# Performance work log

Hardware: AMD Instinct MI355X
Metric: run time of the kernel (lower is better)

Reference implementation:

```python
import math
import jax, jax.numpy as jnp
from jax import lax

D_MODEL = 1024
BATCH = 8
SEQ = 4096
DEPTH = 2

GRID_W = 64
CTX_LEN = 256
MIX_WIDTH = 2 * D_MODEL

SSD_WIDTH = D_MODEL
SSD_HEADDIM = 64
SSD_HEADS = SSD_WIDTH // SSD_HEADDIM
SSD_GROUPS = 2
SSD_HPG = SSD_HEADS // SSD_GROUPS
SSD_STATE = 128
SSD_GN = SSD_GROUPS * SSD_STATE
SSD_CONV_DIM = SSD_WIDTH + 2 * SSD_GN
SSD_CONV_K = 5
SSD_CHUNK = 128

GLA_WIDTH = D_MODEL // 2
GLA_HEADS = 4
GLA_DK = GLA_WIDTH // (2 * GLA_HEADS)
GLA_DV = GLA_WIDTH // GLA_HEADS
GLA_RANK = 16
GLA_TAU = 16.0
GLA_CHUNK = 64

S5_WIDTH = D_MODEL // 2
S5_GROUP = 16
S5_GROUPS = S5_WIDTH // S5_GROUP
S5_STATE = 64

IN_SIZES = (SSD_WIDTH, SSD_CONV_DIM, 2 * SSD_HEADS,
            GLA_HEADS * GLA_DK, GLA_HEADS * GLA_DK, GLA_WIDTH, GLA_WIDTH, 2 * GLA_RANK,
            S5_WIDTH, S5_WIDTH)
IN_DIM = sum(IN_SIZES)
EPS = 1e-6


def rmsnorm(x, w):
    xf = x.astype(jnp.float32)
    y = xf * lax.rsqrt(jnp.mean(xf * xf, axis=-1, keepdims=True) + EPS)
    return (y * w.astype(jnp.float32)).astype(x.dtype)


def split_in_proj(p):
    parts, start = [], 0
    for size in IN_SIZES:
        parts.append(p[..., start:start + size])
        start += size
    return parts


def dwconv_centred(x, w, b):
    k, ch = w.shape
    y = lax.conv_general_dilated(x, w[:, None, :].astype(x.dtype), window_strides=(1,),
                                 padding=[(k // 2, k // 2)],
                                 dimension_numbers=("NWC", "WIO", "NWC"),
                                 feature_group_count=ch)
    return y + b.astype(x.dtype)


def to_col_major(u, rows):
    bsz, length, d = u.shape
    return u.reshape(bsz, rows, GRID_W, d).transpose(0, 2, 1, 3).reshape(bsz, length, d)


def from_col_major(u, rows):
    bsz, length, d = u.shape
    return u.reshape(bsz, GRID_W, rows, d).transpose(0, 2, 1, 3).reshape(bsz, length, d)


def bidirectional(scan_fwd, scan_bwd, ctx_args, lat_args, h0):
    flip = lambda t: jnp.flip(t, axis=1)
    y_cf, h_cf = scan_fwd(*ctx_args, h0)
    y_lf, _ = scan_fwd(*lat_args, h_cf)
    y_cb, h_cb = scan_bwd(*[flip(t) for t in ctx_args], h0)
    y_lb, _ = scan_bwd(*[flip(t) for t in lat_args], h_cb)
    return y_cf + flip(y_cb), y_lf + flip(y_lb)


def segsum(a):
    t = a.shape[-1]
    cs = jnp.cumsum(a, axis=-1)
    diff = cs[..., :, None] - cs[..., None, :]
    return jnp.where(jnp.tril(jnp.ones((t, t), bool)), diff, -jnp.inf)


def ssd_scan(x, da, bm, cm, h0):
    bsz, length, g, r, p = x.shape
    n = bm.shape[-1]
    nc = length // SSD_CHUNK
    x = x.reshape(bsz, nc, SSD_CHUNK, g, r, p)
    bm = bm.reshape(bsz, nc, SSD_CHUNK, g, n)
    cm = cm.reshape(bsz, nc, SSD_CHUNK, g, n)
    da = da.reshape(bsz, nc, SSD_CHUNK, g, r).transpose(0, 3, 4, 1, 2)
    acs = jnp.cumsum(da, axis=-1)
    decay = jnp.exp(segsum(da))
    cb = jnp.einsum("bclgn,bcsgn->bgcls", cm, bm)
    y_diag = jnp.einsum("bgrcls,bcsgrp->bclgrp", cb[:, :, None] * decay, x)
    decay_states = jnp.exp(acs[..., -1:] - acs)
    states = jnp.einsum("bclgn,bgrcl,bclgrp->bcgrpn", bm, decay_states, x)

    def step(h, inp):
        dec, st = inp
        return h * dec[..., None, None] + st, h

    h_fin, h_prev = lax.scan(step, h0, (jnp.exp(acs[..., -1]).transpose(3, 0, 1, 2),
                                        states.transpose(1, 0, 2, 3, 4, 5)))
    y_off = jnp.einsum("bclgn,cbgrpn,bgrcl->bclgrp", cm, h_prev, jnp.exp(acs))
    return (y_diag + y_off).reshape(bsz, length, g, r, p), h_fin


def gla_scan(q, k, v, g, s0):
    bsz, length, h, dk = q.shape
    dv = v.shape[-1]
    nc = length // GLA_CHUNK
    q = q.reshape(bsz, nc, GLA_CHUNK, h, dk)
    k = k.reshape(bsz, nc, GLA_CHUNK, h, dk)
    v = v.reshape(bsz, nc, GLA_CHUNK, h, dv)
    b = jnp.cumsum(g.reshape(bsz, nc, GLA_CHUNK, h, dk), axis=2)
    b_last = b[:, :, -1]
    qe = q * jnp.exp(b)
    ke = k * jnp.exp(-b)
    kd = k * jnp.exp(b_last[:, :, None] - b)
    lower = jnp.tril(jnp.ones((GLA_CHUNK, GLA_CHUNK), bool))
    attn = jnp.where(lower, jnp.einsum("bcthd,bcshd->bchts", qe, ke), 0.0)
    o = jnp.einsum("bchts,bcshv->bcthv", attn, v)
    upd = jnp.einsum("bcshd,bcshv->bchdv", kd, v)

    def step(s, inp):
        dec, u = inp
        return s * dec[..., None] + u, s

    s_fin, s_prev = lax.scan(step, s0, (jnp.exp(b_last).transpose(1, 0, 2, 3),
                                        upd.transpose(1, 0, 2, 3, 4)))
    o = o + jnp.einsum("bcthd,cbhdv->bcthv", qe, s_prev)
    return o.reshape(bsz, length, h, dv), s_fin


def s5_scan(bu, h0, lam_bar):
    bu = bu.at[:, 0].add(lam_bar * h0)
    a = jnp.broadcast_to(lam_bar, bu.shape)

    def combine(e1, e2):
        a1, b1 = e1
        a2, b2 = e2
        return a1 * a2, a2 * b1 + b2

    _, h = lax.associative_scan(combine, (a, bu), axis=1)
    return h


def ssd_branch(z_c, xbc_c, dt_c, z_l, xbc_l, dt_l, conv_w, conv_b, a_log, dt_bias, d_skip, norm_w):
    f32 = jnp.float32
    a_neg = -jnp.exp(a_log.astype(f32))

    def prep(xbc, dt):
        bsz, length = xbc.shape[:2]
        xbc = jax.nn.silu(dwconv_centred(xbc, conv_w, conv_b)).astype(f32)
        xs = xbc[..., :SSD_WIDTH].reshape(bsz, length, SSD_GROUPS, SSD_HPG, SSD_HEADDIM)
        bm = xbc[..., SSD_WIDTH:SSD_WIDTH + SSD_GN].reshape(bsz, length, SSD_GROUPS, SSD_STATE)
        cm = xbc[..., SSD_WIDTH + SSD_GN:].reshape(bsz, length, SSD_GROUPS, SSD_STATE)
        dt = jax.nn.softplus(dt.astype(f32).reshape(bsz, length, 2, SSD_HEADS) + dt_bias.astype(f32))
        return xs, bm, cm, dt.reshape(bsz, length, 2, SSD_GROUPS, SSD_HPG)

    def make_scan(d):
        a_d = a_neg[d].reshape(SSD_GROUPS, SSD_HPG)

        def scan_fn(xs, bm, cm, dt, h0):
            dt_d = dt[:, :, d]
            return ssd_scan(xs * dt_d[..., None], dt_d * a_d, bm, cm, h0)
        return scan_fn

    ctx_args = prep(xbc_c, dt_c)
    lat_args = prep(xbc_l, dt_l)
    h0 = jnp.zeros((xbc_c.shape[0], SSD_GROUPS, SSD_HPG, SSD_HEADDIM, SSD_STATE), f32)
    y_c, y_l = bidirectional(make_scan(0), make_scan(1), ctx_args, lat_args, h0)
    dsk = d_skip.astype(f32).reshape(SSD_GROUPS, SSD_HPG, 1)

    def finish(y, xs, z):
        bsz, length = z.shape[:2]
        y = (y + dsk * xs).reshape(bsz, length, SSD_WIDTH) * jax.nn.silu(z.astype(f32))
        y = y.reshape(bsz, length, SSD_GROUPS, SSD_WIDTH // SSD_GROUPS)
        y = y * lax.rsqrt(jnp.mean(y * y, axis=-1, keepdims=True) + EPS)
        return (y.reshape(bsz, length, SSD_WIDTH) * norm_w.astype(f32)).astype(z.dtype)

    return finish(y_c, ctx_args[0], z_c), finish(y_l, lat_args[0], z_l)


def gla_branch(q_c, k_c, v_c, lr_c, gate_c, q_l, k_l, v_l, lr_l, gate_l, w_lr, b_lr, norm_w):
    f32 = jnp.float32

    def prep(q, k, v, lr):
        bsz, length = q.shape[:2]
        q = q.astype(f32).reshape(bsz, length, GLA_HEADS, GLA_DK) * GLA_DK ** -0.5
        k = k.astype(f32).reshape(bsz, length, GLA_HEADS, GLA_DK)
        v = v.astype(f32).reshape(bsz, length, GLA_HEADS, GLA_DV)
        lr = lr.astype(f32).reshape(bsz, length, 2, GLA_RANK)
        logit = jnp.einsum("blxr,xrk->blxk", lr, w_lr.astype(f32)) + b_lr.astype(f32)
        g = jax.nn.log_sigmoid(logit) / GLA_TAU
        return q, k, v, g.reshape(bsz, length, 2, GLA_HEADS, GLA_DK)

    def make_scan(d):
        def scan_fn(q, k, v, g, s0):
            return gla_scan(q, k, v, g[:, :, d], s0)
        return scan_fn

    ctx_args = prep(q_c, k_c, v_c, lr_c)
    lat_args = prep(q_l, k_l, v_l, lr_l)
    s0 = jnp.zeros((q_c.shape[0], GLA_HEADS, GLA_DK, GLA_DV), f32)
    o_c, o_l = bidirectional(make_scan(0), make_scan(1), ctx_args, lat_args, s0)

    def finish(o, gate):
        bsz, length = gate.shape[:2]
        o = o * lax.rsqrt(jnp.mean(o * o, axis=-1, keepdims=True) + EPS) * norm_w.astype(f32)
        return (o.reshape(bsz, length, GLA_WIDTH) * jax.nn.silu(gate.astype(f32))).astype(gate.dtype)

    return finish(o_c, gate_c), finish(o_l, gate_l)


def s5_branch(u_c, gate_c, u_l, gate_l, lam_re, lam_im, log_step, b_re, b_im, c_re, c_im,
              d_skip, glu_w, glu_b):
    f32 = jnp.float32
    bmat = lax.complex(b_re.astype(f32), b_im.astype(f32))

    def make_scan(d):
        lam = lax.complex(lam_re[d].astype(f32), lam_im[d].astype(f32))
        lam_bar = jnp.exp(lam * jnp.exp(log_step[d].astype(f32))[:, None])
        b_bar = ((lam_bar - 1.0) / lam)[..., None] * bmat
        cmat = lax.complex(c_re[d].astype(f32), c_im[d].astype(f32))

        def scan_fn(u, h0):
            bu = jnp.einsum("blgh,gph->blgp", u.astype(jnp.complex64), b_bar)
            h = s5_scan(bu, h0, lam_bar)
            return jnp.einsum("blgp,ghp->blgh", h, cmat).real, h[:, -1]
        return scan_fn

    def prep(u):
        bsz, length = u.shape[:2]
        return (u.astype(f32).reshape(bsz, length, S5_GROUPS, S5_GROUP),)

    ctx_args = prep(u_c)
    lat_args = prep(u_l)
    h0 = jnp.zeros((u_c.shape[0], S5_GROUPS, S5_STATE), jnp.complex64)
    y_c, y_l = bidirectional(make_scan(0), make_scan(1), ctx_args, lat_args, h0)
    dsk = d_skip.astype(f32).reshape(S5_GROUPS, S5_GROUP)

# ... rest of the reference not shown
```

## Files before the change

### kernel.hip

```cpp
#include <hip/hip_runtime.h>
#include <hip/hip_cooperative_groups.h>
#include <cstdio>
namespace cg = cooperative_groups;

typedef unsigned short u16;
using bf16x8 = __attribute__((ext_vector_type(8))) short;
using bf16x4 = __attribute__((ext_vector_type(4))) short;
using f32x4 = __attribute__((ext_vector_type(4))) float;
using f32x16 = __attribute__((ext_vector_type(16))) float;
using u32x4 = __attribute__((ext_vector_type(4))) unsigned;
#define DI __device__ __forceinline__

constexpr int DM = 1024, NLAT = 32768, NCTX = 2048, NTOK = 34816, IND = 5184, MIXW = 2048;
constexpr int C_XBC = 1024, C_BM = 2048, C_CM = 2304, C_DT = 2560, C_Q = 2592, C_K = 2848, C_V = 3104, C_GG = 3616,
              C_LR = 4128, C_U5 = 4160, C_SG = 4672;
constexpr float EPSF = 1e-6f;
constexpr int SMEM_BYTES = 81920;
constexpr int NPHASE = 16;

constexpr size_t WS_P = 0;
constexpr size_t WS_Y = WS_P + (size_t)NTOK * IND * 2;
constexpr size_t WS_WIN = WS_Y + (size_t)NTOK * MIXW * 2;
constexpr size_t WS_WOUT = WS_WIN + (size_t)IND * DM * 2;
constexpr size_t WS_GLU = WS_WOUT + (size_t)DM * MIXW * 2;
// ... 45 lines not shown
  v += DPPF(v, 0.f, 0x112, 0xf);
  v += DPPF(v, 0.f, 0x114, 0xf);
  v += DPPF(v, 0.f, 0x118, 0xf);
  v += DPPF(v, 0.f, 0x142, 0xa);
  v += DPPF(v, 0.f, 0x143, 0xc);
  return v;
}
DI bf16x8 ld8(const u16* p) { return *reinterpret_cast<const bf16x8*>(p); }
DI bf16x8 ld44(const u16* p0, const u16* p1) {
  bf16x4 a = *reinterpret_cast<const bf16x4*>(p0), b = *reinterpret_cast<const bf16x4*>(p1);
  return __builtin_shufflevector(a, b, 0, 1, 2, 3, 4, 5, 6, 7);
}
DI bf16x8 packacc(const f32x4& a, const f32x4& b) {
  uint4 u; u.x = pack2(a[0], a[1]); u.y = pack2(a[2], a[3]); u.z = pack2(b[0], b[1]); u.w = pack2(b[2], b[3]);
  return __builtin_bit_cast(bf16x8, u);
}

__device__ void phase_prep(const Params& p, unsigned char* smem) {
  float* sc = (float*)smem;
  float* red = sc + 9 * 1024;
  const int tid = opaque_tid();
  float* modb = (float*)(p.ws + WS_MOD);
  bool filled = false;
  for (int it = blockIdx.x; it < 96 + 128; it += gridDim.x) {
    if (it < 96) {
      if (!filled) {
        for (int idx = tid; idx < 9216; idx += 256) {
          int r = idx >> 10, k = idx & 1023;
          float v = r < 8 ? p.in[opq(1)][r * 1024 + k] : p.in[opq(3)][k];
          sc[idx] = siluf(v);
        }
        filled = true;
        __syncthreads();
      }
      const int l = it / 48, j0 = (it % 48) * 64, kg = tid >> 6, jj = tid & 63;
      float a[9];
#pragma unroll
      for (int r = 0; r < 9; ++r) a[r] = 0.f;
      const float* W = p.in[opq(5)] + (size_t)l * 1024 * 3072 + j0 + jj;
      for (int k = kg * 256; k < kg * 256 + 256; ++k) {
        float wv = W[(size_t)k * 3072];
#pragma unroll
        for (int r = 0; r < 9; ++r) a[r] += sc[r * 1024 + k] * wv;
      }
#pragma unroll
      for (int r = 0; r < 9; ++r) red[(kg * 9 + r) * 64 + jj] = a[r];
      __syncthreads();
      for (int idx = tid; idx < 576; idx += 256) {
        int r = idx >> 6, j = idx & 63;
        float s = red[(0 * 9 + r) * 64 + j] + red[(1 * 9 + r) * 64 + j] + red[(2 * 9 + r) * 64 + j] + red[(3 * 9 + r) * 64 + j];
        modb[(l * 9 + r) * 3072 + j0 + j] = s + p.in[opq(6)][l * 3072 + j0 + j];
      }
      __syncthreads();
    } else {
      const int q = it - 96, l = q >> 6, d = (q >> 5) & 1, g = q & 31;
      unsigned char* base = p.ws + WS_S5C + (size_t)q * 8704;
      u16* BbarM = (u16*)base;
      u16* CmT = (u16*)(base + 4096);
      float* lamb = (float*)(base + 8192);
      const float st = expf(p.in[opq(20)][(l * 2 + d) * 32 + g]);
      for (int idx = tid; idx < 1024; idx += 256) {
        const int pp = idx >> 4, hh = idx & 15;
        const int li = ((l * 2 + d) * 32 + g) * 64 + pp;
        const float lre = p.in[opq(18)][li], lim = p.in[opq(19)][li];
        const float a = lre * st, bb = lim * st;
        const float ea = expf(a), sn = sinf(bb), cs = cosf(bb), s2 = sinf(0.5f * bb);
        const float lbre = ea * cs, lbim = ea * sn;
        const float nre = expm1f(a) * cs - 2.f * s2 * s2, nim = lbim;
        const float den = lre * lre + lim * lim;
        const float cre = (nre * lre + nim * lim) / den, cim = (nim * lre - nre * lim) / den;
        const int bi = ((l * 32 + g) * 64 + pp) * 16 + hh;
        const float bre = p.in[opq(21)][bi], bim = p.in[opq(22)][bi];
        BbarM[(2 * pp) * 16 + hh] = f2bf(cre * bre - cim * bim);
        BbarM[(2 * pp + 1) * 16 + hh] = f2bf(cre * bim + cim * bre);
        const int cidx = (((l * 2 + d) * 32 + g) * 16 + hh) * 64 + pp;
        CmT[hh * 128 + 2 * pp] = f2bf(p.in[opq(23)][cidx]);
        CmT[hh * 128 + 2 * pp + 1] = f2bf(-p.in[opq(24)][cidx]);
        if (hh == 0) { lamb[2 * pp] = lbre; lamb[2 * pp + 1] = lbim; }
      }
    }
  }
}

__device__ void phase_pre(const Params& p, int l, unsigned char* smem) {
  const int tid = opaque_tid(), lane = tid & 63, w = tid >> 6;
  const float* hl = l == 0 ? p.in[opq(0)] : p.out;
  const float* hc = l == 0 ? p.in[opq(2)] : (const float*)(p.ws + WS_HCTX);
  const float* nw = p.in[opq(4)] + l * 1024;
  const float* modb = (const float*)(p.ws + WS_MOD) + l * 9 * 3072;
  u16* U = (u16*)(p.ws + WS_Y);
  const bool cm = (l & 1);
  for (int r = blockIdx.x * 4 + w; r < NTOK; r += gridDim.x * 4) {
    const float* src; const float* mrow;
    if (r < NLAT) {
      int b = r >> 12, sp = r & 4095;
      int s = cm ? (((sp & 63) << 6) | (sp >> 6)) : sp;
      src = hl + ((size_t)(b * 4096 + s)) * 1024; mrow = modb + b * 3072;
    } else { src = hc + (size_t)(r - NLAT) * 1024; mrow = modb + 8 * 3072; }
    float4 v[4]; float ss = 0.f;
#pragma unroll
    for (int q = 0; q < 4; ++q) {
      v[q] = *reinterpret_cast<const float4*>(src + lane * 4 + q * 256);
      ss += v[q].x * v[q].x + v[q].y * v[q].y + v[q].z * v[q].z + v[q].w * v[q].w;
    }
#pragma unroll
    for (int o = 32; o > 0; o >>= 1) ss += __shfl_xor(ss, o);
    const float rs = rsqrtf(ss * (1.f / 1024.f) + EPSF);
#pragma unroll
    for (int q = 0; q < 4; ++q) {
      const int col = lane * 4 + q * 256;
      float4 n4 = *reinterpret_cast<const float4*>(nw + col);
      float4 sh = *reinterpret_cast<const float4*>(mrow + col);
      float4 s4 = *reinterpret_cast<const float4*>(mrow + 1024 + col);
      float u0 = v[q].x * rs * n4.x * (1.f + s4.x) + sh.x;
      float u1 = v[q].y * rs * n4.y * (1.f + s4.y) + sh.y;
      float u2 = v[q].z * rs * n4.z * (1.f + s4.z) + sh.z;
      float u3 = v[q].w * rs * n4.w * (1.f + s4.w) + sh.w;
      uint2 o; o.x = pack2(u0, u1); o.y = pack2(u2, u3);
      *reinterpret_cast<uint2*>(U + (size_t)r * 1024 + col) = o;
    }
  }
  float* tile = (float*)smem;
  for (int t = blockIdx.x; t < 1296 + 512 + 128; t += gridDim.x) {
    const float* src; int sld, k0, n0, kind; u16* dst; int dld;
    if (t < 1296) { kind = 0; k0 = (t / 81) * 64; n0 = (t % 81) * 64; src = p.in[opq(7)] + (size_t)l * 1024 * IND; sld = IND; dst = (u16*)(p.ws + WS_WIN); dld = 1024; }
    else if (t < 1808) { int q = t - 1296; kind = 1; k0 = (q / 16) * 64; n0 = (q % 16) * 64; src = p.in[opq(8)] + (size_t)l * 2048 * 1024; sld = 1024; dst = (u16*)(p.ws + WS_WOUT); dld = 2048; }
    else { int q = t - 1808; kind = 2; k0 = (q / 16) * 64; n0 = (q % 16) * 64; src = p.in[opq(26)] + (size_t)l * 512 * 1024; sld = 1024; dst = (u16*)(p.ws + WS_GLU); dld = 512; }
    __syncthreads();
#pragma unroll
    for (int rr = 0; rr < 4; ++rr) {
      int i = (tid >> 4) + 16 * rr, j = (tid & 15) * 4;
      float4 v = *reinterpret_cast<const float4*>(src + (size_t)(k0 + i) * sld + n0 + j);
      if (kind == 1 && k0 + i < 1024) { float s = p.in[opq(14)][l * 1024 + k0 + i]; v.x *= s; v.y *= s; v.z *= s; v.w *= s; }
      tile[i * 65 + j] = v.x; tile[i * 65 + j + 1] = v.y; tile[i * 65 + j + 2] = v.z; tile[i * 65 + j + 3] = v.w;
    }
    __syncthreads();
#pragma unroll
    for (int rr = 0; rr < 2; ++rr) {
      int n = (tid >> 3) + 32 * rr, i0 = (tid & 7) * 8;
      uint4 o;
      o.x = pack2(tile[(i0 + 0) * 65 + n], tile[(i0 + 1) * 65 + n]);
      o.y = pack2(tile[(i0 + 2) * 65 + n], tile[(i0 + 3) * 65 + n]);
      o.z = pack2(tile[(i0 + 4) * 65 + n], tile[(i0 + 5) * 65 + n]);
      o.w = pack2(tile[(i0 + 6) * 65 + n], tile[(i0 + 7) * 65 + n]);
      int drow = n0 + n;
      if (kind == 2) { int o_ = n0 + n, half = o_ >> 9, rem = o_ & 511; drow = (rem >> 6) * 128 + ((rem & 63) >> 4) * 32 + half * 16 + (rem & 15); }
      *reinterpret_cast<uint4*>(dst + (size_t)drow * dld + k0 + i0) = o;
    }
  }
}

template <int BN, int MODE>
__device__ void gemm_tile(const Params& p, int l, const u16* __restrict__ A, int lda, const u16* __restrict__ Bt, int ldb,
                          int K, int m0, int n0, unsigned char* smem) {
  constexpr int WN = BN / 2, NF = WN / 16, NBL = BN * 8 / 256;
  u16* As = (u16*)smem;
  u16* Bs = As + 128 * 64;
  const int tid = opaque_tid(), lane = tid & 63, w = tid >> 6, wr = w >> 1, wc = w & 1, fr = lane & 15, fq = lane >> 4;
  f32x4 acc[4][NF];
#pragma unroll
  for (int m = 0; m < 4; ++m)
#pragma unroll
    for (int n = 0; n < NF; ++n) acc[m][n] = f32x4{0.f, 0.f, 0.f, 0.f};
  constexpr int STAGE = (128 + BN) * 64;
  const int nk = K / 64;
#define GLDS(OFF, KT) do { const int k0_ = (KT) * 64; \
    _Pragma("unroll") for (int i = 0; i < 4; ++i) { const int id = tid + 256 * i, row = id >> 3, c = (id & 7) ^ ((id >> 4) & 7); \
      __builtin_amdgcn_global_load_lds((const unsigned*)(A + (size_t)(m0 + row) * lda + k0_ + c * 8), (unsigned*)(As + (OFF) + id * 8), 16, 0, 0); } \
    _Pragma("unroll") for (int i = 0; i < NBL; ++i) { const int id = tid + 256 * i, row = id >> 3, c = (id & 7) ^ ((id >> 4) & 7); \
      __builtin_amdgcn_global_load_lds((const unsigned*)(Bt + (size_t)(n0 + row) * ldb + k0_ + c * 8), (unsigned*)(Bs + (OFF) + id * 8), 16, 0, 0); } } while (0)
#define COMPUTE(OFF) do { \
    _Pragma("unroll") for (int kk = 0; kk < 2; ++kk) { \
      bf16x8 af[4], bfr[NF]; \
      _Pragma("unroll") for (int m = 0; m < 4; ++m) af[m] = ld8(As + (OFF) + (wr * 64 + m * 16 + fr) * 64 + (((kk * 4 + fq) ^ (fr >> 1)) * 8)); \
      _Pragma("unroll") for (int n = 0; n < NF; ++n) bfr[n] = ld8(Bs + (OFF) + (wc * WN + n * 16 + fr) * 64 + (((kk * 4 + fq) ^ (fr >> 1)) * 8)); \
      __builtin_amdgcn_s_setprio(1); \
      _Pragma("unroll") for (int m = 0; m < 4; ++m) \
        _Pragma("unroll") for (int n = 0; n < NF; ++n) acc[m][n] = mfma16(bfr[n], af[m], acc[m][n]);     \
      __builtin_amdgcn_s_setprio(0); } } while (0)
  float f0[4], f1[4];
  if constexpr (MODE == 2) {
    const float* rsb = (const float*)(p.ws + WS_RS);
#pragma unroll
    for (int m = 0; m < 4; ++m) {
      const float2 r2 = *reinterpret_cast<const float2*>(rsb + (size_t)(m0 + wr * 64 + m * 16 + fr) * 2);
      f0[m] = r2.x * rcpf(r2.y); f1[m] = r2.y;
    }
  }
  __syncthreads();
  GLDS(0, 0);
  asm volatile("s_waitcnt vmcnt(0)" ::: "memory");
  __syncthreads();
  for (int kt = 0; kt < nk; ++kt) {
    const int cur = (kt & 1) * STAGE, nxt = STAGE - cur;
    if (kt + 1 < nk) GLDS(nxt, kt + 1);
    COMPUTE(cur);
    if constexpr (MODE == 2) {
      if (kt == 7 || kt == 15) {
#pragma unroll
        for (int m = 0; m < 4; ++m)
#pragma unroll
          for (int n = 0; n < NF; ++n)
#pragma unroll
            for (int j = 0; j < 4; ++j) acc[m][n][j] *= (kt == 7) ? f0[m] : f1[m];
      }
    }
    asm volatile("s_waitcnt vmcnt(0)" ::: "memory");
    __syncthreads();
  }
#define GLOAD(x)
#define LSTORE(x)
#undef GLOAD
#undef LSTORE
#undef COMPUTE
  if constexpr (MODE == 0) {
    u16* P = (u16*)(p.ws + WS_P);
    constexpr int SLD = WN + 8;
    u16* stg = (u16*)smem + w * 16 * SLD;
    constexpr int CPR = WN / 8;
    __syncthreads();
#pragma unroll
    for (int m = 0; m < 4; ++m) {
      wave_lds_sync();
#pragma unroll
      for (int n = 0; n < NF; ++n) {
        uint2 o; o.x = pack2(acc[m][n][0], acc[m][n][1]); o.y = pack2(acc[m][n][2], acc[m][n][3]);
        *reinterpret_cast<uint2*>(stg + fr * SLD + n * 16 + fq * 4) = o;
      }
      wave_lds_sync();
      for (int id = lane; id < 16 * CPR; id += 64) {
        int row = id / CPR, ch = id % CPR;
        uint4 v = *reinterpret_cast<const uint4*>(stg + row * SLD + ch * 8);
        *reinterpret_cast<uint4*>(P + (size_t)(m0 + wr * 64 + m * 16 + row) * IND + n0 + wc * WN + ch * 8) = v;
      }
    }
  } else if constexpr (MODE == 1) {
    const u16* P = (const u16*)(p.ws + WS_P);
    u16* Y = (u16*)(p.ws + WS_Y);
    const float* gb = p.in[opq(27)] + l * 1024;
    const int tn = n0 >> 7;
#pragma unroll
    for (int q = 0; q < 2; ++q) {
      const int oc = tn * 64 + (wc * 2 + q) * 16 + fq * 4;
      const f32x4 b0 = *reinterpret_cast<const f32x4*>(gb + oc), b1 = *reinterpret_cast<const f32x4*>(gb + 512 + oc);
#pragma unroll
      for (int m = 0; m < 4; ++m) {
        const size_t row = (size_t)(m0 + wr * 64 + m * 16 + fr);
        const uint2 sgv = *reinterpret_cast<const uint2*>(P + row * IND + C_SG + oc);
        const float sg[4] = {bflo(sgv.x), bfhi(sgv.x), bflo(sgv.y), bfhi(sgv.y)};
        float y[4];
#pragma unroll
        for (int j = 0; j < 4; ++j) {
          const float val = acc[m][2 * q][j] + b0[j], gt = acc[m][2 * q + 1][j] + b1[j];
          y[j] = val * rcpf(1.f + __expf(-gt)) * siluf(sg[j]);
        }
        uint2 o; o.x = pack2(y[0], y[1]); o.y = pack2(y[2], y[3]);
        *reinterpret_cast<uint2*>(Y + row * MIXW + 1536 + oc) = o;
      }
    }
  } else {
    const float* modb = (const float*)(p.ws + WS_MOD) + l * 9 * 3072;
    const bool cm = (l & 1);
    const float* hs = l == 0 ? p.in[opq(0)] : p.out;
    float* stg = (float*)smem + w * (16 * 68);
    __syncthreads();
#pragma unroll
    for (int m = 0; m < 4; ++m) {
#pragma unroll
      for (int n = 0; n < NF; ++n) *reinterpret_cast<f32x4*>(stg + fr * 68 + n * 16 + fq * 4) = acc[m][n];
      wave_lds_sync();
#pragma unroll
      for (int k = 0; k < 4; ++k) {
        const int id = lane + 64 * k, rowi = id >> 4, ch = id & 15;
        const f32x4 a = *reinterpret_cast<const f32x4*>(stg + rowi * 68 + ch * 4);
        const int r = m0 + wr * 64 + m * 16 + rowi, col = n0 + wc * WN + ch * 4;
        const float* src; float* dst; const float* gt;
        if (r < NLAT) {
          const int b = r >> 12, sp = r & 4095;
          const int sq = cm ? (((sp & 63) << 6) | (sp >> 6)) : sp;
          const size_t idx = ((size_t)(b * 4096 + sq)) * 1024 + col;
          src = hs + idx; dst = p.out + idx; gt = modb + b * 3072 + 2048 + col;
        } else {
          const size_t idx = (size_t)(r - NLAT) * 1024 + col;
          src = p.in[opq(2)] + idx; dst = (float*)(p.ws + WS_HCTX) + idx; gt = modb + 8 * 3072 + 2048 + col;
        }
        const f32x4 h = *reinterpret_cast<const f32x4*>(src), gv = *reinterpret_cast<const f32x4*>(gt);
        f32x4 o;
        o[0] = h[0] + gv[0] * a[0]; o[1] = h[1] + gv[1] * a[1]; o[2] = h[2] + gv[2] * a[2]; o[3] = h[3] + gv[3] * a[3];
        *reinterpret_cast<f32x4*>(dst) = o;
      }
      wave_lds_sync();
    }
  }
  __syncthreads();
}

__device__ void phase_conv(const Params& p, int l) {
  u16* P = (u16*)(p.ws + WS_P);
  const float* cw = p.in[opq(9)] + (size_t)l * 5 * 1536;
  const float* cb = p.in[opq(10)] + l * 1536;
  const int tid = opaque_tid(), cq = tid & 7, sgi = tid >> 3;
  for (int it = blockIdx.x; it < 768; it += gridDim.x) {
    const bool isctx = it >= 384;
    const int q = isctx ? it - 384 : it, b = q / 48, cgp = q % 48;
    const int L = isctx ? 256 : 4096, seg = L / 32, rowbase = isctx ? NLAT + b * 256 : b * 4096;
    const int ch = cgp * 32 + cq * 4;
    float4 wk[5];
#pragma unroll
    for (int k = 0; k < 5; ++k) wk[k] = *reinterpret_cast<const float4*>(cw + k * 1536 + ch);
    const float4 bias = *reinterpret_cast<const float4*>(cb + ch);
    u16* rp = P + (size_t)rowbase * IND + C_XBC + ch;
    const int a = sgi * seg;
    auto ld = [&](int sp) -> float4 {
      float4 r = make_float4(0.f, 0.f, 0.f, 0.f);
      if (sp >= 0 && sp < L) {
        uint2 v = *reinterpret_cast<const uint2*>(rp + (size_t)sp * IND);
        r.x = bflo(v.x); r.y = bfhi(v.x); r.z = bflo(v.y); r.w = bfhi(v.y);
      }
      return r;
    };
    float4 r0 = ld(a - 2), r1 = ld(a - 1), r2 = ld(a), r3 = ld(a + 1);
    const float4 e0 = ld(a + seg), e1 = ld(a + seg + 1);
    __syncthreads();
    auto ldraw = [&](int sp) -> uint2 {
      uint2 v = make_uint2(0u, 0u);
      if (sp < a + seg) v = *reinterpret_cast<const uint2*>(rp + (size_t)sp * IND);
      return v;
    };
    uint2 nraw[8];
#pragma unroll
    for (int j = 0; j < 8; ++j) nraw[j] = ldraw(a + 2 + j);
    for (int t0 = a; t0 < a + seg; t0 += 8) {
      uint2 cur[8];
#pragma unroll
      for (int j = 0; j < 8; ++j) cur[j] = nraw[j];
      if (t0 + 8 < a + seg) {
#pragma unroll
        for (int j = 0; j < 8; ++j) nraw[j] = ldraw(t0 + 10 + j);
      }
#pragma unroll
      for (int j = 0; j < 8; ++j) {
        const int sp = t0 + 2 + j;
        float4 r4;
        if (sp < a + seg) {
          const unsigned c0_ = pin(cur[j].x), c1_ = pin(cur[j].y);
          r4 = make_float4(bflo(c0_), bfhi(c0_), bflo(c1_), bfhi(c1_));
        } else r4 = (sp == a + seg) ? e0 : e1;
        float o0 = bias.x + wk[0].x * r0.x + wk[1].x * r1.x + wk[2].x * r2.x + wk[3].x * r3.x + wk[4].x * r4.x;
        float o1 = bias.y + wk[0].y * r0.y + wk[1].y * r1.y + wk[2].y * r2.y + wk[3].y * r3.y + wk[4].y * r4.y;
        float o2 = bias.z + wk[0].z * r0.z + wk[1].z * r1.z + wk[2].z * r2.z + wk[3].z * r3.z + wk[4].z * r4.z;
        float o3 = bias.w + wk[0].w * r0.w + wk[1].w * r1.w + wk[2].w * r2.w + wk[3].w * r3.w + wk[4].w * r4.w;
        uint2 o; o.x = pack2(siluf(o0), siluf(o1)); o.y = pack2(siluf(o2), siluf(o3));
        *reinterpret_cast<uint2*>(rp + (size_t)(t0 + j) * IND) = o;
        r0 = r1; r1 = r2; r2 = r3; r3 = r4;
      }
    }
    __syncthreads();
  }
}


__device__ void ssd_item(const Params& p, int l, int part, int item, unsigned char* smem) {
  u16* Bs = (u16*)smem;
  u16* Ms = Bs;
  u16* Cs = (u16*)(smem + 17408);
  u16* BT = (u16*)(smem + 34816);
  u16* xT = (u16*)(smem + 53248);
  u16* xwT = (u16*)(smem + 62464);
  float* dts = (float*)(smem + 71680);
  float* acs = dts + 64;
  float* wts = acs + 64;
  float* ssql = wts + 64;
  float* tots = ssql + 256;
  u16* ystg = (u16*)(smem + 73600);
  const int tid0 = opaque_tid();
  const int b = item >> 5, hd = (item >> 1) & 15, dir = item & 1, g = hd >> 3;
  u16* P = (u16*)(p.ws + WS_P);
  u16* Y = (u16*)(p.ws + WS_Y);
  float* ssq = (float*)(p.ws + WS_SSQ);
  float* stsave = (float*)(p.ws + WS_WIN) + (size_t)item * 8192;
  const float Dsk = p.in[opq(13)][l * 16 + hd];
  f32x4 hacc[8];
  if (part == 1) {
#pragma unroll
    for (int i = 0; i < 8; ++i) hacc[i] = *reinterpret_cast<const f32x4*>(stsave + (i * 256 + tid0) * 4);
  } else {
#pragma unroll
    for (int i = 0; i < 8; ++i) hacc[i] = f32x4{0.f, 0.f, 0.f, 0.f};
  }
  const int nseg = part == 0 ? 3 : 1;
  for (int seg = 0; seg < nseg; ++seg) {
    bool isctx; int sdir, ci0, ci1, mode;
    if (part == 1) { isctx = false; sdir = dir; ci0 = 32; ci1 = 64; mode = 2; }
    else if (seg == 0) { if (!(dir == 0 && l == 0)) continue; isctx = true; sdir = 1; ci0 = 0; ci1 = 4; mode = 1; }
    else if (seg == 1) { isctx = true; sdir = dir; ci0 = 0; ci1 = 4; mode = (dir == 0 && l == 0) ? 2 : 0; }
    else { isctx = false; sdir = dir; ci0 = 0; ci1 = 32; mode = 1; }
    if (part == 0 && seg <= 1) {
#pragma unroll
      for (int i = 0; i < 8; ++i) hacc[i] = f32x4{0.f, 0.f, 0.f, 0.f};
    }
    __threadfence();
    __syncthreads();
    const float aneg = -expf(p.in[opq(11)][(l * 2 + sdir) * 16 + hd]);
    const float dtb = p.in[opq(12)][(l * 2 + sdir) * 16 + hd];
    const int nch = isctx ? 4 : 64;
    const int rowbase = isctx ? NLAT + b * 256 : b * 4096;
#pragma unroll
    for (int i = 0; i < 8; ++i) asm volatile("" : "+v"(hacc[i]));
    u32x4 rx[2], rbm[4], rcm[4];
    unsigned rawdt = 0u;
    {
      const int tid = tid0, lane = tid & 63, w = tid >> 6;
      const int cL = (sdir ? nch - 1 - ci0 : ci0) * 64;
#pragma unroll
      for (int k = 0; k < 2; ++k) {
        const int id = tid + 256 * k, pch = id >> 6, i = id & 63;
        const int tau = sdir ? cL + 63 - i : cL + i;
// ... 640 lines not shown
#pragma unroll
      for (int kk = 0; kk < 4; ++kk) {
        bf16x8 a0 = ld8(hb + fr * 136 + kk * 32 + fq * 8);
        bf16x8 a1 = ld8(hb + (16 + fr) * 136 + kk * 32 + fq * 8);
        ya[0] = mfma16(a0, Cf[kk], ya[0]);
        ya[1] = mfma16(a1, Cf[kk], ya[1]);
      }
      pin4(tmpv);
      if (mode == 1) {
        u32x4 o;
        o[0] = pack2(ya[0][0], ya[0][1]); o[1] = pack2(ya[0][2], ya[0][3]); o[2] = pack2(ya[1][0], ya[1][1]); o[3] = pack2(ya[1][2], ya[1][3]);
        const int qs = fq * 16 + fr;
        *reinterpret_cast<u32x4*>(Y + (size_t)(rowbase + c0 + (qs >> 1)) * MIXW + 1536 + g * 16 + (qs & 1) * 8) = o;
      } else if (mode == 2) {
#pragma unroll
        for (int rt = 0; rt < 2; ++rt)
#pragma unroll
          for (int j = 0; j < 4; ++j) {
            const int i = rt * 16 + fq * 4 + j;
            const int tau = sdir ? c0 + 31 - i : c0 + i;
            const size_t row = (size_t)(rowbase + tau);
            const int e = 7 - (rt * 4 + j);
            const unsigned pw = tmpv[e >> 1];
            const float yf = (e & 1) ? bfhi(pw) : bflo(pw);
            const float u = bf2f(ust[i * 16 + fr]);
            const float x = yf + ya[rt][j] + dsk * u;
            const float th = 1.f - 2.f * rcpf(1.f + __expf(2.f * 0.7978845608028654f * (x + 0.044715f * x * x * x)));
            const float ge = 0.5f * x * (1.f + th);
            if (isctx) G5C[(row - NLAT) * 512 + g * 16 + fr] = f2bf(ge);
            else P[row * IND + C_U5 + g * 16 + fr] = f2bf(ge);
          }
      }
    }
  }
  if (part == 0) { stsave[lane * 2] = hre; stsave[lane * 2 + 1] = him; }
}

__device__ void ssd_norm_rows(const Params& p, int nrows) {
  const int tid = opaque_tid();
  const float* ssq = (const float*)(p.ws + WS_SSQ);
  float* rsb = (float*)(p.ws + WS_RS);
  for (int i = blockIdx.x * 256 + tid; i < nrows * 2; i += gridDim.x * 256) {
    const float* sp = ssq + (size_t)i * 8;
    const float sum = sp[0] + sp[1] + sp[2] + sp[3] + sp[4] + sp[5] + sp[6] + sp[7];
    rsb[i] = rsqrtf(sum * (1.f / 512.f) + EPSF);
  }
}

__device__ void phase_final(const Params& p) {
  const int tid = opaque_tid(), lane = tid & 63, w = tid >> 6;
  const float* nw = p.in[opq(28)];
  for (int r = blockIdx.x * 4 + w; r < NLAT; r += gridDim.x * 4) {
    float* src = p.out + (size_t)r * 1024;
    float4 v[4]; float ss = 0.f;
#pragma unroll
    for (int q = 0; q < 4; ++q) {
      v[q] = *reinterpret_cast<const float4*>(src + lane * 4 + q * 256);
      ss += v[q].x * v[q].x + v[q].y * v[q].y + v[q].z * v[q].z + v[q].w * v[q].w;
    }
#pragma unroll
    for (int o = 32; o > 0; o >>= 1) ss += __shfl_xor(ss, o);
    const float rs = rsqrtf(ss * (1.f / 1024.f) + EPSF);
#pragma unroll
    for (int q = 0; q < 4; ++q) {
      const int col = lane * 4 + q * 256;
      float4 n4 = *reinterpret_cast<const float4*>(nw + col);
      float4 o = make_float4(v[q].x * rs * n4.x, v[q].y * rs * n4.y, v[q].z * rs * n4.z, v[q].w * rs * n4.w);
      *reinterpret_cast<float4*>(src + col) = o;
    }
  }
}


#define XB_TMO      128
#define XB_XCNT(j)  (256  + 64 * (j))
#define XB_XSUB(j)  (1280 + 64 * (j))
#define XB_XGEN(j)  (2304 + 64 * (j))
#define XB_TOP      3328
#define XB_TOPGEN   3392
#define XCD_BAR_WORDS 3456
#define XB_SPIN_CAP (1u << 20)
DI unsigned xb_ld(unsigned* p) { return __hip_atomic_load(p, __ATOMIC_RELAXED, __HIP_MEMORY_SCOPE_AGENT); }
DI unsigned xb_add(unsigned* p, unsigned v) { return __hip_atomic_fetch_add(p, v, __ATOMIC_RELAXED, __HIP_MEMORY_SCOPE_AGENT); }
DI unsigned xb_xcc_id() { return (unsigned)__builtin_amdgcn_s_getreg((3 << 11) | 20) & 0xFu; }
#define XB_SPIN(cond, bar) do { unsigned _sp = 0; while (cond) { __builtin_amdgcn_s_sleep(1); \
    if ((++_sp & 255u) == 0u) { if (xb_ld(&(bar)[XB_TMO])) break; if (_sp > XB_SPIN_CAP) { atomicAdd(&(bar)[XB_TMO], 1u); break; } } } } while (0)
struct XcdBarrier { unsigned* bar; unsigned x, nloc, nx; };
DI XcdBarrier xcd_barrier_post(unsigned* bar) {
  XcdBarrier b; b.bar = bar; b.x = xb_xcc_id(); b.nloc = 0u; b.nx = 0u;
  if (threadIdx.x == 0) (void)xb_add(&bar[XB_XCNT(b.x)], 1u);
  return b;
}
DI void xcd_barrier_complete(unsigned* bar, unsigned x, unsigned& nloc, unsigned& nx) {
  const unsigned G = gridDim.x;
  unsigned sum, cnt, mine, sp = 0u;
  for (;;) {
    sum = 0u; cnt = 0u; mine = 0u;
#pragma unroll
    for (unsigned j = 0; j < 16; ++j) { const unsigned c = xb_ld(&bar[XB_XCNT(j)]); sum += c; cnt += (c > 0u) ? 1u : 0u; mine = (j == x) ? c : mine; }
    if (sum == G) break;
    __builtin_amdgcn_s_sleep(1);
    if ((++sp & 255u) == 0u) { if (xb_ld(&bar[XB_TMO])) break; if (sp > XB_SPIN_CAP) { atomicAdd(&bar[XB_TMO], 1u); break; } }
  }
  nloc = mine > 0u ? mine : 1u; nx = cnt > 0u ? cnt : 1u;
}
DI void xcd_barrier(XcdBarrier& b) {
  asm volatile("s_waitcnt vmcnt(0)" ::: "memory");
  __syncthreads();
  if (threadIdx.x == 0) {
    unsigned* bar = b.bar;
    __builtin_amdgcn_s_waitcnt(0);
    if (b.nloc == 0u) xcd_barrier_complete(bar, b.x, b.nloc, b.nx);
    const unsigned nloc = b.nloc, nx = b.nx;
    const unsigned old = xb_add(&bar[XB_XSUB(b.x)], 1u);
    const unsigned gen = old / nloc;
    if (old + 1u == (gen + 1u) * nloc) {
      __builtin_amdgcn_fence(__ATOMIC_RELEASE, "agent");
      asm volatile("s_waitcnt vmcnt(0)" ::: "memory");
      const unsigned og = xb_add(&bar[XB_TOP], 1u);
      const unsigned tg = og / nx;
      if (og + 1u == (tg + 1u) * nx) xb_add(&bar[XB_TOPGEN], 1u);
      else XB_SPIN(xb_ld(&bar[XB_TOPGEN]) == tg, bar);
      __builtin_amdgcn_fence(__ATOMIC_ACQUIRE, "agent");
      xb_add(&bar[XB_XGEN(b.x)], 1u);
      asm volatile("s_waitcnt vmcnt(0)" ::: "memory");
    } else {
      XB_SPIN(xb_ld(&bar[XB_XGEN(b.x)]) == gen, bar);
      __builtin_amdgcn_fence(__ATOMIC_ACQUIRE, "agent");
      asm volatile("s_waitcnt vmcnt(0)" ::: "memory");
    }
  }
  __syncthreads();
}

__global__ void __launch_bounds__(256, 2) fwd_megakernel(Params p) {
  extern __shared__ __attribute__((aligned(16))) unsigned char smem[];
  cg::grid_group grid = cg::this_grid();
  XcdBarrier xb = xcd_barrier_post((unsigned*)(p.ws + WS_BAR));
  const int ph_lo = p.ph_lo, ph_hi = p.ph_hi;
  for (int ph = ph_lo; ph < ph_hi; ++ph) {
    if (ph == 0) {
      phase_prep(p, smem);
    } else if (ph == NPHASE - 1) {
      phase_final(p);
    } else {
      const int l = (ph - 1) / 7, sub = (ph - 1) % 7;
      const int mt = (l == 1) ? 256 : 272;
      if (sub == 0) {
        phase_pre(p, l, smem);
      } else if (sub == 1) {
        const u16* U = (const u16*)(p.ws + WS_Y);
        const u16* W = (const u16*)(p.ws + WS_WIN);
        const int xcd = blockIdx.x & 7, slot = blockIdx.x >> 3, nslots = gridDim.x >> 3;
        for (int u = slot; u < 918; u += nslots) {
          const int pnl = u / 306, v = u % 306;
          gemm_tile<192, 0>(p, l, U, 1024, W, 1024, 1024, (xcd * 34 + v / 9) * 128, (pnl * 9 + v % 9) * 192, smem);
        }
      } else if (sub == 2) {
        phase_conv(p, l);
      } else if (sub == 3 || sub == 4) {
        const int part = sub - 3;
        for (int k = 0;; ++k) {
          int it;
          if (gridDim.x == 512) {
            if (k > 0) break;
            const int blk = blockIdx.x;
            const int q = blk < 256 ? blk - 64 : 192 + (blk - 448);
            const int sit = q < 128 ? q * 2 : (q - 128) * 2 + 1;
            it = blk < 64 ? 256 + blk : blk < 256 ? sit : blk < 320 ? -1 : blk < 448 ? blk : sit;
          } else {
            it = blockIdx.x + k * gridDim.x;
            if (it >= 448) break;
          }
          if (it >= 0) {
            if (it < 256) ssd_item(p, l, part, it, smem);
            else if (it < 320) gla_item(p, l, part, it - 256, smem);
            else s5_item(p, l, part, it - 320, smem);
          }
          __syncthreads();
        }
      } else if (sub == 5) {
        const u16* W = (const u16*)(p.ws + WS_GLU);
        const int xcd = blockIdx.x & 7, slot = blockIdx.x >> 3, nslots = gridDim.x >> 3, mtx = mt >> 3;
        for (int u = slot; u < mtx * 8; u += nslots) {
          const int t = (xcd * mtx) * 8 + u;
          const int m0 = (t >> 3) * 128;
          if (m0 < NLAT) gemm_tile<128, 1>(p, l, (const u16*)(p.ws + WS_P) + C_U5, IND, W, 512, 512, m0, (t & 7) * 128, smem);
          else gemm_tile<128, 1>(p, l, (const u16*)(p.ws + WS_G5C) - (size_t)NLAT * 512, 512, W, 512, 512, m0, (t & 7) * 128, smem);
        }
        ssd_norm_rows(p, mt * 128);
      } else {
        const u16* A = (const u16*)(p.ws + WS_Y);
        const u16* W = (const u16*)(p.ws + WS_WOUT);
        const int xcd = blockIdx.x & 7, slot = blockIdx.x >> 3, nslots = gridDim.x >> 3, mtx = mt >> 3;
        for (int u = slot; u < mtx * 8; u += nslots) {
          const int t = (xcd * mtx) * 8 + u;
          gemm_tile<128, 2>(p, l, A, MIXW, W, MIXW, MIXW, (t >> 3) * 128, (t & 7) * 128, smem);
        }
      }
    }
    if (ph + 1 < ph_hi) {
      if (ph_hi < 0) grid.sync();
      xcd_barrier(xb);
    }
  }
}

extern "C" void kernel_launch(void* const* d_in, const int* in_sizes, int n_in, void* d_out, int out_size, void* d_ws,
                              size_t ws_size, hipStream_t stream) {
  static int grid_blocks = 0;
  if (grid_blocks == 0) {
    if (n_in != 29 || ws_size < WS_END) { fprintf(stderr, "kernel_launch: bad n_in %d / ws %zu (need %zu)\n", n_in, ws_size, (size_t)WS_END); grid_blocks = -1; return; }
    int dev = 0, cus = 0, per_cu = 0;
    hipGetDevice(&dev);
    hipDeviceGetAttribute(&cus, hipDeviceAttributeMultiprocessorCount, dev);
    hipFuncSetAttribute((const void*)fwd_megakernel, hipFuncAttributeMaxDynamicSharedMemorySize, SMEM_BYTES);
    hipOccupancyMaxActiveBlocksPerMultiprocessor(&per_cu, (const void*)fwd_megakernel, 256, SMEM_BYTES);
    if (per_cu < 1) per_cu = 1;
    if (per_cu > 2) per_cu = 2;
    grid_blocks = cus * per_cu;
    fprintf(stderr, "kernel_launch: cus %d per_cu %d grid %d\n", cus, per_cu, grid_blocks);
  }
  if (grid_blocks < 0) return;
  Params p{};
  for (int i = 0; i < 29; ++i) p.in[i] = (const float*)d_in[i];
  p.out = (float*)d_out; p.ws = (unsigned char*)d_ws; p.ph_lo = 0; p.ph_hi = NPHASE;
  if (hipMemsetAsync((char*)d_ws + WS_BAR, 0, 16384, stream) != hipSuccess) { fprintf(stderr, "kernel_launch: memset of the barrier words failed\n"); return; }
  void* args[] = {&p};
  hipError_t e = hipLaunchCooperativeKernel((const void*)fwd_megakernel, dim3(grid_blocks), dim3(256), args, SMEM_BYTES, stream);
  if (e != hipSuccess) fprintf(stderr, "cooperative launch failed: %s (grid %d)\n", hipGetErrorString(e), grid_blocks);
}
```

Baseline: 3.385 ms.

## Prefetch next GEMM tile's first K-slice during current tile's last iteration

Each persistent block now issues async global-to-LDS loads for the first K-stage of its next output tile while computing the last K-stage of the current tile. The epilogue staging buffers move past the first stage so the prefetched data is not overwritten. This hides the load latency at the start of each tile across the three GEMM phases. In exchange it adds parameters and LDS-aliasing constraints, and relies on the outstanding loads completing before the next tile's first barrier.

```diff
diff --git a/kernel.hip b/kernel.hip
--- a/kernel.hip
+++ b/kernel.hip
@@ -221,7 +221,8 @@
 
 template <int BN, int MODE>
 __device__ void gemm_tile(const Params& p, int l, const u16* __restrict__ A, int lda, const u16* __restrict__ Bt, int ldb,
-                          int K, int m0, int n0, unsigned char* smem) {
+                          int K, int m0, int n0, unsigned char* smem,
+                          bool pre, bool has_next, const u16* __restrict__ An, int ldan, int m0n, int n0n) {
   constexpr int WN = BN / 2, NF = WN / 16, NBL = BN * 8 / 256;
   u16* As = (u16*)smem;
   u16* Bs = As + 128 * 64;
@@ -257,12 +258,20 @@
     }
   }
   __syncthreads();
-  GLDS(0, 0);
+  if (!pre) GLDS(0, 0);
   asm volatile("s_waitcnt vmcnt(0)" ::: "memory");
   __syncthreads();
   for (int kt = 0; kt < nk; ++kt) {
     const int cur = (kt & 1) * STAGE, nxt = STAGE - cur;
     if (kt + 1 < nk) GLDS(nxt, kt + 1);
+    else if (has_next) {
+#pragma unroll
+      for (int i = 0; i < 4; ++i) { const int id = tid + 256 * i, row = id >> 3, c = (id & 7) ^ ((id >> 4) & 7);
+        __builtin_amdgcn_global_load_lds((const unsigned*)(An + (size_t)(m0n + row) * ldan + c * 8), (unsigned*)(As + id * 8), 16, 0, 0); }
+#pragma unroll
+      for (int i = 0; i < NBL; ++i) { const int id = tid + 256 * i, row = id >> 3, c = (id & 7) ^ ((id >> 4) & 7);
+        __builtin_amdgcn_global_load_lds((const unsigned*)(Bt + (size_t)(n0n + row) * ldb + c * 8), (unsigned*)(Bs + id * 8), 16, 0, 0); }
+    }
     COMPUTE(cur);
     if constexpr (MODE == 2) {
       if (kt == 7 || kt == 15) {
@@ -274,7 +283,7 @@
             for (int j = 0; j < 4; ++j) acc[m][n][j] *= (kt == 7) ? f0[m] : f1[m];
       }
     }
-    asm volatile("s_waitcnt vmcnt(0)" ::: "memory");
+    if (kt + 1 < nk) asm volatile("s_waitcnt vmcnt(0)" ::: "memory");
     __syncthreads();
   }
 #define GLOAD(x)
@@ -285,7 +294,7 @@
   if constexpr (MODE == 0) {
     u16* P = (u16*)(p.ws + WS_P);
     constexpr int SLD = WN + 8;
-    u16* stg = (u16*)smem + w * 16 * SLD;
+    u16* stg = (u16*)smem + STAGE + w * 16 * SLD;
     constexpr int CPR = WN / 8;
     __syncthreads();
 #pragma unroll
@@ -331,7 +340,7 @@
     const float* modb = (const float*)(p.ws + WS_MOD) + l * 9 * 3072;
     const bool cm = (l & 1);
     const float* hs = l == 0 ? p.in[opq(0)] : p.out;
-    float* stg = (float*)smem + w * (16 * 68);
+    float* stg = (float*)((u16*)smem + STAGE) + w * (16 * 68);
     __syncthreads();
 #pragma unroll
     for (int m = 0; m < 4; ++m) {
@@ -1278,9 +1287,14 @@
         const u16* U = (const u16*)(p.ws + WS_Y);
         const u16* W = (const u16*)(p.ws + WS_WIN);
         const int xcd = blockIdx.x & 7, slot = blockIdx.x >> 3, nslots = gridDim.x >> 3;
+        bool pre = false;
         for (int u = slot; u < 918; u += nslots) {
           const int pnl = u / 306, v = u % 306;
-          gemm_tile<192, 0>(p, l, U, 1024, W, 1024, 1024, (xcd * 34 + v / 9) * 128, (pnl * 9 + v % 9) * 192, smem);
+          const int u2 = u + nslots, pnl2 = u2 / 306, v2 = u2 % 306;
+          const bool hn = u2 < 918;
+          gemm_tile<192, 0>(p, l, U, 1024, W, 1024, 1024, (xcd * 34 + v / 9) * 128, (pnl * 9 + v % 9) * 192, smem,
+                            pre, hn, U, 1024, (xcd * 34 + v2 / 9) * 128, (pnl2 * 9 + v2 % 9) * 192);
+          pre = hn;
         }
       } else if (sub == 2) {
         phase_conv(p, l);
@@ -1308,20 +1322,29 @@
       } else if (sub == 5) {
         const u16* W = (const u16*)(p.ws + WS_GLU);
         const int xcd = blockIdx.x & 7, slot = blockIdx.x >> 3, nslots = gridDim.x >> 3, mtx = mt >> 3;
+        const u16* Alat = (const u16*)(p.ws + WS_P) + C_U5;
+        const u16* Actx = (const u16*)(p.ws + WS_G5C) - (size_t)NLAT * 512;
+        bool pre = false;
         for (int u = slot; u < mtx * 8; u += nslots) {
-          const int t = (xcd * mtx) * 8 + u;
-          const int m0 = (t >> 3) * 128;
-          if (m0 < NLAT) gemm_tile<128, 1>(p, l, (const u16*)(p.ws + WS_P) + C_U5, IND, W, 512, 512, m0, (t & 7) * 128, smem);
-          else gemm_tile<128, 1>(p, l, (const u16*)(p.ws + WS_G5C) - (size_t)NLAT * 512, 512, W, 512, 512, m0, (t & 7) * 128, smem);
+          const int t = (xcd * mtx) * 8 + u, t2 = t + nslots;
+          const int m0 = (t >> 3) * 128, m0n = (t2 >> 3) * 128;
+          const bool hn = u + nslots < mtx * 8;
+          const u16* Ac = m0 < NLAT ? Alat : Actx; const int ldc = m0 < NLAT ? IND : 512;
+          const u16* An = m0n < NLAT ? Alat : Actx; const int ldn = m0n < NLAT ? IND : 512;
+          gemm_tile<128, 1>(p, l, Ac, ldc, W, 512, 512, m0, (t & 7) * 128, smem, pre, hn, An, ldn, m0n, (t2 & 7) * 128);
+          pre = hn;
         }
         ssd_norm_rows(p, mt * 128);
       } else {
         const u16* A = (const u16*)(p.ws + WS_Y);
         const u16* W = (const u16*)(p.ws + WS_WOUT);
         const int xcd = blockIdx.x & 7, slot = blockIdx.x >> 3, nslots = gridDim.x >> 3, mtx = mt >> 3;
+        bool pre = false;
         for (int u = slot; u < mtx * 8; u += nslots) {
-          const int t = (xcd * mtx) * 8 + u;
-          gemm_tile<128, 2>(p, l, A, MIXW, W, MIXW, MIXW, (t >> 3) * 128, (t & 7) * 128, smem);
+          const int t = (xcd * mtx) * 8 + u, t2 = t + nslots;
+          const bool hn = u + nslots < mtx * 8;
+          gemm_tile<128, 2>(p, l, A, MIXW, W, MIXW, MIXW, (t >> 3) * 128, (t & 7) * 128, smem, pre, hn, A, MIXW, (t2 >> 3) * 128, (t2 & 7) * 128);
+          pre = hn;
         }
       }
     }
```

Result: no change. 3.361 ms (-0.7%).
